# Performance work log

Measured on AMD Instinct MI355X. Metric: run time of the kernel, lower is better.

The kernel has to match this reference:

```python
"""Hybrid decoder block: parallel multi-scale causal pooling mixer and native sparse attention (NSA),
merged by per-channel sigmoid gates (Griffin-style), followed by one output projection.

Inputs: x (BATCH, SEQ, D_MODEL) float32 plus per-layer parameters stacked over DEPTH.
Output: (BATCH, SEQ, D_MODEL) = final RMSNorm of the residual stream.
"""
import jax, jax.numpy as jnp
from jax import lax
import numpy as np

D_MODEL = 2048
BATCH = 1
SEQ = 8192
DEPTH = 1

POOL_WIDTH = D_MODEL // 2
POOL_WINDOWS = (2, 4, 8, 16)
N_POOL_GROUPS = len(POOL_WINDOWS)
POOL_GROUP = POOL_WIDTH // N_POOL_GROUPS
N_Q_HEADS = 16
N_KV_HEADS = 4
GROUP = N_Q_HEADS // N_KV_HEADS
HEAD_DIM = D_MODEL // N_Q_HEADS
NSA_WIDTH = N_Q_HEADS * HEAD_DIM
KV_WIDTH = N_KV_HEADS * HEAD_DIM
CMP_BLOCK = 32
CMP_STRIDE = 16
CMP_HIDDEN = 2 * HEAD_DIM
SEL_BLOCK = 64
N_SEL = 16
WINDOW = 512
Q_BLOCK = 128
ROPE_THETA = 10000.0
EPS = 1e-6
NEG = -1e30
FORCE = 1e6
N_BRANCHES = 2
IN_SPLITS = (POOL_WIDTH, POOL_WIDTH, NSA_WIDTH, KV_WIDTH, KV_WIDTH, KV_WIDTH, KV_WIDTH,
             KV_WIDTH, KV_WIDTH, NSA_WIDTH, 3 * N_Q_HEADS)
D_IN = sum(IN_SPLITS)


def rmsnorm(x, w):
    xf = x.astype(jnp.float32)
    y = xf * lax.rsqrt(jnp.mean(xf * xf, axis=-1, keepdims=True) + EPS)
    return (y * w.astype(jnp.float32)).astype(x.dtype)


def rope(x, pos):
    half = HEAD_DIM // 2
    inv = ROPE_THETA ** (-jnp.arange(half, dtype=jnp.float32) / half)
    ang = pos.astype(jnp.float32)[:, None] * inv[None, :]
    cos = jnp.cos(ang)[None, :, None, :]
    sin = jnp.sin(ang)[None, :, None, :]
    xf = x.astype(jnp.float32)
    x1, x2 = xf[..., :half], xf[..., half:]
    return jnp.concatenate([x1 * cos - x2 * sin, x2 * cos + x1 * sin], axis=-1).astype(x.dtype)


def pool_mixer(u, mix, scale):
    b, s, _ = u.shape
    ug = u.reshape(b, s, N_POOL_GROUPS, POOL_GROUP)
    uf = ug.astype(jnp.float32)
    c = jnp.pad(jnp.cumsum(uf, axis=1), ((0, 0), (1, 0), (0, 0), (0, 0)))
    t = np.arange(s)
    win = np.array(POOL_WINDOWS)
    lo = np.maximum(t[:, None] + 1 - win[None, :], 0)
    cnt = jnp.asarray(np.minimum(t[:, None] + 1, win[None, :]).astype(np.float32))
    c_lo = c[:, lo, np.arange(N_POOL_GROUPS)[None, :]]
    mean = (c[:, 1:] - c_lo) / cnt[None, :, :, None]
    pooled = (mean - uf).astype(u.dtype)
    z = jnp.einsum("bsgc,gcd->bsgd", pooled, mix).reshape(b, s, POOL_WIDTH)
    return z * scale


def compress(kraw, pe, w1, w2):
    s = kraw.shape[1]
    n_cmp = (s - CMP_BLOCK) // CMP_STRIDE + 1
    idx = np.arange(n_cmp)[:, None] * CMP_STRIDE + np.arange(CMP_BLOCK)[None, :]
    kb = kraw[:, idx] + pe[None, None, :, None, :]
    hdn = jax.nn.silu(jnp.einsum("bnlhd,ldf->bnhf", kb, w1))
    return jnp.einsum("bnhf,fe->bnhe", hdn, w2)


def nsa_attention(q, kc, vc, ks, vs, kw, vw, gates):
    b, s = q.shape[0], q.shape[1]
    n_cmp = kc.shape[1]
    n_blk = s // SEL_BLOCK
    n_sel = min(N_SEL, n_blk)
    scale = HEAD_DIM ** -0.5
    cmp_end = jnp.arange(n_cmp) * CMP_STRIDE + CMP_BLOCK - 1
    ratio = SEL_BLOCK // CMP_STRIDE
    sub = CMP_BLOCK // CMP_STRIDE
    sel_idx = (np.arange(n_blk)[:, None, None] * ratio + np.arange(ratio)[None, :, None]
               - np.arange(sub)[None, None, :]).reshape(n_blk, ratio * sub)
    sel_valid = jnp.asarray((sel_idx >= 0) & (sel_idx < n_cmp))
    sel_idx = np.clip(sel_idx, 0, n_cmp - 1)
    ks_blk = ks.reshape(b, n_blk, SEL_BLOCK, N_KV_HEADS, HEAD_DIM).transpose(0, 3, 1, 2, 4)
    vs_blk = vs.reshape(b, n_blk, SEL_BLOCK, N_KV_HEADS, HEAD_DIM).transpose(0, 3, 1, 2, 4)
    kw_pad = jnp.pad(kw, ((0, 0), (WINDOW, 0), (0, 0), (0, 0)))
    vw_pad = jnp.pad(vw, ((0, 0), (WINDOW, 0), (0, 0), (0, 0)))
    gather = jax.vmap(jax.vmap(lambda kt, ix: kt[ix]))
    jblk = jnp.arange(n_blk)

    def block(i):
        s0 = i * Q_BLOCK
        qb = lax.dynamic_slice_in_dim(q, s0, Q_BLOCK, axis=1)
        gb = lax.dynamic_slice_in_dim(gates, s0, Q_BLOCK, axis=1)
        tpos = s0 + jnp.arange(Q_BLOCK)
        sc = jnp.einsum("bqhgd,bnhd->bhgqn", qb, kc, preferred_element_type=jnp.float32) * scale
        cvalid = cmp_end[None, :] <= tpos[:, None]
        p_c = jnp.where(cvalid, jax.nn.softmax(jnp.where(cvalid, sc, NEG), axis=-1), 0.0)
        o_c = jnp.einsum("bhgqn,bnhe->bqhge", p_c.astype(vc.dtype), vc)
        imp_c = p_c.sum(axis=2)
        imp = jnp.where(sel_valid, imp_c[..., sel_idx], 0.0).sum(-1)
        jt = (tpos // SEL_BLOCK)[:, None]
        forced = (jblk[None, :] == 0) | (jblk[None, :] == jt) | (jblk[None, :] == jt - 1)
        imp = jnp.where(forced, FORCE, imp)
        imp = jnp.where(jblk[None, :] > jt, NEG, imp)
        _, top = lax.top_k(imp, n_sel)
        kg = gather(ks_blk, top)
        vg = gather(vs_blk, top)
        kpos = top[..., None] * SEL_BLOCK + jnp.arange(SEL_BLOCK)
        svalid = kpos <= tpos[None, None, :, None, None]
        ss = jnp.einsum("bqhgd,bhqnld->bhgqnl", qb, kg, preferred_element_type=jnp.float32) * scale
        ss = jnp.where(svalid[:, :, None], ss, NEG)
        p_s = jax.nn.softmax(ss.reshape(ss.shape[:4] + (-1,)), axis=-1).reshape(ss.shape)
        o_s = jnp.einsum("bhgqnl,bhqnle->bqhge", p_s.astype(vg.dtype), vg)
        kwb = lax.dynamic_slice_in_dim(kw_pad, s0, WINDOW + Q_BLOCK, axis=1)
        vwb = lax.dynamic_slice_in_dim(vw_pad, s0, WINDOW + Q_BLOCK, axis=1)
        wpos = s0 - WINDOW + jnp.arange(WINDOW + Q_BLOCK)
        diff = tpos[:, None] - wpos[None, :]
        wvalid = (diff >= 0) & (diff < WINDOW) & (wpos[None, :] >= 0)
        sw = jnp.einsum("bqhgd,bkhd->bhgqk", qb, kwb, preferred_element_type=jnp.float32) * scale
        p_w = jax.nn.softmax(jnp.where(wvalid, sw, NEG), axis=-1)
        o_w = jnp.einsum("bhgqk,bkhe->bqhge", p_w.astype(vwb.dtype), vwb)
        return gb[..., 0:1] * o_c + gb[..., 1:2] * o_s + gb[..., 2:3] * o_w

    out = lax.map(block, jnp.arange(s // Q_BLOCK))
    return out.transpose(1, 0, 2, 3, 4, 5).reshape(b, s, NSA_WIDTH)


def setup_inputs(seed: int = 0) -> dict:
    key = jax.random.key(seed)
    ks = jax.random.split(key, 20)
    f32 = jnp.float32
    nrm = lambda k, shape, fan: jax.random.normal(k, shape, f32) * (fan ** -0.5)
    L = DEPTH
    return {
        "x": jax.random.normal(ks[0], (BATCH, SEQ, D_MODEL), f32),
        "norm_w": 1.0 + 0.05 * jax.random.normal(ks[1], (L, D_MODEL), f32),
        "w_in": nrm(ks[2], (L, D_MODEL, D_IN), D_MODEL),
        "pool_mix": nrm(ks[3], (L, N_POOL_GROUPS, POOL_GROUP, POOL_GROUP), POOL_GROUP),
        "pool_scale": 1.0 + 0.1 * jax.random.normal(ks[4], (L, POOL_WIDTH), f32),
        "cmp_pe_k": 0.1 * jax.random.normal(ks[5], (L, CMP_BLOCK, HEAD_DIM), f32),
        "cmp_w1_k": nrm(ks[6], (L, CMP_BLOCK, HEAD_DIM, CMP_HIDDEN), CMP_BLOCK * HEAD_DIM),
        "cmp_w2_k": nrm(ks[7], (L, CMP_HIDDEN, HEAD_DIM), CMP_HIDDEN),
        "cmp_pe_v": 0.1 * jax.random.normal(ks[8], (L, CMP_BLOCK, HEAD_DIM), f32),
        "cmp_w1_v": nrm(ks[9], (L, CMP_BLOCK, HEAD_DIM, CMP_HIDDEN), CMP_BLOCK * HEAD_DIM),
        "cmp_w2_v": nrm(ks[10], (L, CMP_HIDDEN, HEAD_DIM), CMP_HIDDEN),
        "w_pool_out": nrm(ks[11], (L, POOL_WIDTH, D_MODEL), POOL_WIDTH),
        "w_nsa_out": nrm(ks[12], (L, NSA_WIDTH, D_MODEL), NSA_WIDTH),
        "w_merge": nrm(ks[13], (L, D_MODEL, N_BRANCHES * D_MODEL), D_MODEL),
        "b_merge": 0.01 * jax.random.normal(ks[14], (L, N_BRANCHES * D_MODEL), f32),
        "w_out": nrm(ks[15], (L, D_MODEL, D_MODEL), D_MODEL),
        "final_norm_w": 1.0 + 0.05 * jax.random.normal(ks[16], (D_MODEL,), f32),
    }


def reference(x, norm_w, w_in, pool_mix, pool_scale, cmp_pe_k, cmp_w1_k, cmp_w2_k,
              cmp_pe_v, cmp_w1_v, cmp_w2_v, w_pool_out, w_nsa_out, w_merge, b_merge,
              w_out, final_norm_w):
    b, s, _ = x.shape
    pos = jnp.arange(s)
    n_cmp = (s - CMP_BLOCK) // CMP_STRIDE + 1
    cmp_pos = jnp.arange(n_cmp) * CMP_STRIDE + CMP_BLOCK - 1
    split_at = np.cumsum(IN_SPLITS)[:-1].tolist()
    for layer in range(DEPTH):
        h = rmsnorm(x, norm_w[layer])
        proj = h @ w_in[layer]
        (u_pool, g_pool, q, kc_raw, vc_raw, k_sel, v_sel, k_win, v_win,
         g_nsa, g_br) = jnp.split(proj, split_at, axis=-1)
        y_pool = pool_mixer(u_pool, pool_mix[layer], pool_scale[layer]) * jax.nn.silu(g_pool)
        y_a = y_pool @ w_pool_out[layer]
        heads = lambda t, n: t.reshape(b, s, n, HEAD_DIM)
        qh = rope(heads(q, N_Q_HEADS), pos).reshape(b, s, N_KV_HEADS, GROUP, HEAD_DIM)
        kc = rope(compress(heads(kc_raw, N_KV_HEADS), cmp_pe_k[layer], cmp_w1_k[layer],
                           cmp_w2_k[layer]), cmp_pos)
        vc = compress(heads(vc_raw, N_KV_HEADS), cmp_pe_v[layer], cmp_w1_v[layer], cmp_w2_v[layer])
        ksh = rope(heads(k_sel, N_KV_HEADS), pos)
        kwh = rope(heads(k_win, N_KV_HEADS), pos)
        gates = jax.nn.sigmoid(g_br).reshape(b, s, N_KV_HEADS, GROUP, 3)
        o_nsa = nsa_attention(qh, kc, vc, ksh, heads(v_sel, N_KV_HEADS), kwh,
                              heads(v_win, N_KV_HEADS), gates)
        y_b = (o_nsa * jax.nn.silu(g_nsa)) @ w_nsa_out[layer]
        gm = jax.nn.sigmoid(h @ w_merge[layer] + b_merge[layer]).reshape(b, s, N_BRANCHES, D_MODEL)
        merged = gm[:, :, 0] * y_a + gm[:, :, 1] * y_b
        x = x + merged @ w_out[layer]
    return rmsnorm(x, final_norm_w)
```

## Files before the change

### kernel.hip

```cpp
#include <hip/hip_runtime.h>
#include <cstdio>
#include <cstdint>

#define LAS __attribute__((address_space(3)))
#define GAS __attribute__((address_space(1)))
typedef unsigned short bf16_t;
typedef short bf16x8 __attribute__((ext_vector_type(8)));
typedef short s16x4 __attribute__((ext_vector_type(4)));
typedef float f32x4 __attribute__((ext_vector_type(4)));
typedef float f32x16 __attribute__((ext_vector_type(16)));
typedef unsigned u32x4 __attribute__((ext_vector_type(4)));
typedef unsigned u32x2 __attribute__((ext_vector_type(2)));
typedef float f32x2_t __attribute__((ext_vector_type(2)));
typedef __bf16 bf16x2_t __attribute__((ext_vector_type(2)));

#ifndef EXP_QKT2
#define EXP_QKT2 0
#endif
#ifndef DUP_PHASE
#define DUP_PHASE -1
#endif
#ifndef N_LAUNCHES_PER_PHASE
#define N_LAUNCHES_PER_PHASE 0
#endif
// ... 31 lines not shown
constexpr int RING_BYTES = 131072;
constexpr int LDSCTL_OFF = RING_BYTES, MISC_OFF = LDSCTL_OFF + 320;
constexpr int LDS_BYTES = 147456;
constexpr int NWAVES = 8;

#define LDS_WAIT() asm volatile("s_waitcnt lgkmcnt(0)" ::: "memory")
#define VM_WAIT() asm volatile("s_waitcnt vmcnt(0)" ::: "memory")

__device__ __forceinline__ unsigned cvtpk(float lo, float hi) { f32x2_t v = {lo, hi}; bf16x2_t b = __builtin_convertvector(v, bf16x2_t); return __builtin_bit_cast(unsigned, b); }
__device__ __forceinline__ float bf2f(unsigned short h) { return __builtin_bit_cast(float, (unsigned)h << 16); }
__device__ __forceinline__ float bflo(unsigned w) { return __builtin_bit_cast(float, w << 16); }
__device__ __forceinline__ float bfhi(unsigned w) { return __builtin_bit_cast(float, w & 0xffff0000u); }
__device__ __forceinline__ float sigmoidf_(float x) { return __builtin_amdgcn_rcpf(1.0f + __expf(-x)); }
__device__ __forceinline__ float siluf_(float x) { return x * __builtin_amdgcn_rcpf(1.0f + __expf(-x)); }
__device__ __forceinline__ int otid() { int t = threadIdx.x; asm volatile("" : "+v"(t)); return t; }
__device__ __forceinline__ int crow(int r, int hi) { return (r & 3) + 8 * (r >> 2) + 4 * hi; }
__device__ __forceinline__ float wave_sum(float v) {
#pragma unroll
    for (int o = 1; o < 64; o <<= 1) v += __shfl_xor(v, o);
    return v;
}

#define XB_TMO      128
#define XB_XCNT(j)  (256  + 64 * (j))
#define XB_XSUB(j)  (1280 + 64 * (j))
#define XB_XGEN(j)  (2304 + 64 * (j))
#define XB_TOP      3328
#define XB_TOPGEN   3392
#define XCD_BAR_WORDS 3456
#define XB_SPIN_CAP (1u << 18)
// ... 150 lines not shown
    }
    PG8_WAIT_V(0);
    if constexpr (!ALIGN_EPI) { if (wr == 0) PG8_BAR; }
    PG8_BAR;
#undef PG8_SA
#undef PG8_SB
#undef PG8_STAGE
#undef PG8_LDA
#undef PG8_LDB
#undef PG8_MMA
#undef PG8_WAIT_V
#undef PG8_WAIT_L
#undef PG8_BAR
#undef PG8_SCHED
}
}

typedef f32x4 Acc[2][2][4][2];
__device__ __forceinline__ u32x4 pack8(f32x4 a, f32x4 b) { u32x4 w; w.x = cvtpk(a[0], a[1]); w.y = cvtpk(a[2], a[3]); w.z = cvtpk(b[0], b[1]); w.w = cvtpk(b[2], b[3]); return w; }
__device__ __forceinline__ void unpack8(u32x4 w, f32x4& a, f32x4& b) { a = (f32x4){bflo(w.x), bfhi(w.x), bflo(w.y), bfhi(w.y)}; b = (f32x4){bflo(w.z), bfhi(w.z), bflo(w.w), bfhi(w.w)}; }

struct EpiInProj {
    unsigned char* ws; bf16_t* gm; const float* bmerge;
    __device__ __forceinline__ void operator()(const Acc& acc, const pg8::Unit& u, int wr, int wc, int fr, int fq) const {
        const int pn = u.pn;
        bf16_t* dst; int ldc, cb, mode; size_t bjs = 128;
        if (pn < 4)       { dst = (bf16_t*)(ws + WS_U);   ldc = 1024; cb = pn * 256;        mode = 0; }
        else if (pn < 8)  { dst = (bf16_t*)(ws + WS_GP);  ldc = 1024; cb = (pn - 4) * 256;  mode = 1; }
        else if (pn < 16) { dst = (bf16_t*)(ws + WS_Q);   ldc = 2048; cb = (pn - 8) * 256;  mode = 3; }
        else if (pn < 28) { const int k = (pn - 16) >> 1; dst = (bf16_t*)(ws + WS_KCR + (size_t)k * (8 * MiB)); ldc = 512; cb = ((pn - 16) & 1) * 256; mode = (k == 2 || k == 4) ? 3 : 0;
// ... 24 lines not shown
                        o1[2] = v1[2] * cs0[3] - v1[3] * sn0[3]; o1[3] = v1[3] * cs0[3] + v1[2] * sn0[3];
                        v0 = o0; v1 = o1;
                    }
                    *(u32x4*)(rowp + bj * bjs) = pack8(v0, v1);
                }
            }
    }
};
struct EpiYa {
    bf16_t* yag; const bf16_t* gm;
    __device__ __forceinline__ void operator()(const Acc& acc, const pg8::Unit& u, int wr, int wc, int fr, int fq) const {
        const int row0 = u.pm * 256 + wr * 64 + fr, col0 = u.pn * 256 + wc * 32 + 8 * fq;
#pragma unroll
        for (int ai = 0; ai < 2; ++ai)
#pragma unroll
            for (int m = 0; m < 4; ++m) { const size_t r = (size_t)(row0 + ai * 128 + m * 16);
#pragma unroll
                for (int bj = 0; bj < 2; ++bj) { f32x4 g0, g1; unpack8(*(const u32x4*)(gm + r * 4096 + col0 + bj * 128), g0, g1);
                    *(u32x4*)(yag + r * 2048 + col0 + bj * 128) = pack8(acc[ai][bj][m][0] * g0, acc[ai][bj][m][1] * g1); } }
    }
};
struct EpiYb {
    bf16_t* merged; const bf16_t* yag; const bf16_t* gm;
    __device__ __forceinline__ void operator()(const Acc& acc, const pg8::Unit& u, int wr, int wc, int fr, int fq) const {
        const int row0 = u.pm * 256 + wr * 64 + fr, col0 = u.pn * 256 + wc * 32 + 8 * fq;
#pragma unroll
        for (int ai = 0; ai < 2; ++ai)
#pragma unroll
            for (int m = 0; m < 4; ++m) { const size_t r = (size_t)(row0 + ai * 128 + m * 16);
#pragma unroll
                for (int bj = 0; bj < 2; ++bj) { f32x4 g0, g1, y0, y1; unpack8(*(const u32x4*)(gm + r * 4096 + 2048 + col0 + bj * 128), g0, g1);
                    unpack8(*(const u32x4*)(yag + r * 2048 + col0 + bj * 128), y0, y1);
                    *(u32x4*)(merged + r * 2048 + col0 + bj * 128) = pack8(y0 + acc[ai][bj][m][0] * g0, y1 + acc[ai][bj][m][1] * g1); } }
    }
};
constexpr int NSPLIT = 8;
struct EpiSlab {
    float* slab;
    __device__ __forceinline__ void operator()(const Acc& acc, const pg8::Unit& u, int wr, int wc, int fr, int fq) const {
        float* base = slab + ((size_t)((u.pm >> 3) * NSPLIT + u.pn) * 2048 + (size_t)(u.pm & 7) * 256 + wr * 64 + fr) * 256 + wc * 32 + 8 * fq;
#pragma unroll
        for (int ai = 0; ai < 2; ++ai)
#pragma unroll
            for (int m = 0; m < 4; ++m)
#pragma unroll
                for (int bj = 0; bj < 2; ++bj) { float* p = base + (size_t)(ai * 128 + m * 16) * 256 + bj * 128; *(f32x4*)p = acc[ai][bj][m][0]; *(f32x4*)(p + 4) = acc[ai][bj][m][1]; }
    }
};
// ... 78 lines not shown
            const int g = it >> 8, d0 = ((it >> 5) & 7) * 32, kin0 = (it & 31) * 64;
            f32x16 acc0 = f32x16{}, acc1 = f32x16{};
            const float* ap = mix + (size_t)g * 65536 + (size_t)(8 * hh) * 256 + d0 + r;
            const float* bp0 = win + (size_t)(kin0 + r) * 9264 + g * 256 + 8 * hh; const float* bp1 = bp0 + (size_t)32 * 9264;
#pragma unroll 4
            for (int k = 0; k < 16; ++k) {
                f32x4 a0, a1;
#pragma unroll
                for (int j = 0; j < 4; ++j) { a0[j] = ap[(size_t)(k * 16 + j) * 256]; a1[j] = ap[(size_t)(k * 16 + 4 + j) * 256]; }
                const u32x4 af = pack8(a0, a1), b0 = pack8(*(const f32x4*)(bp0 + k * 16), *(const f32x4*)(bp0 + k * 16 + 4)), b1 = pack8(*(const f32x4*)(bp1 + k * 16), *(const f32x4*)(bp1 + k * 16 + 4));
                acc0 = __builtin_amdgcn_mfma_f32_32x32x16_bf16(__builtin_bit_cast(bf16x8, af), __builtin_bit_cast(bf16x8, b0), acc0, 0, 0, 0);
                acc1 = __builtin_amdgcn_mfma_f32_32x32x16_bf16(__builtin_bit_cast(bf16x8, af), __builtin_bit_cast(bf16x8, b1), acc1, 0, 0, 0);
            }
#pragma unroll
            for (int e = 0; e < 16; ++e) { int ee = e; asm volatile("" : "+v"(ee)); bf16_t* rowp = WC + (size_t)(g * 256 + d0 + crow(ee, hh)) * 2048 + kin0 + r;
                const float v0 = acc0[e], v1 = acc1[e], n0_ = __shfl_xor(v0, 1), n1_ = __shfl_xor(v1, 1);
                if ((r & 1) == 0) { *(unsigned*)rowp = cvtpk(v0, n0_); *(unsigned*)(rowp + 32) = cvtpk(v1, n1_); } }
        }
    }
    for (int i = gw * 64 + lane; i < 53248; i += NGW * 64) *(GAS u32x4*)(ws + WS_WCAT + (size_t)13360 * 4096 + (size_t)i * 16) = (u32x4){0u, 0u, 0u, 0u};
    {
        const float* x = a.in[0]; const float* nw = a.in[1]; bf16_t* H = (bf16_t*)(ws + WS_H);
        f32x4 wv[8];
#pragma unroll
        for (int j = 0; j < 8; ++j) wv[j] = *((const f32x4*)nw + lane + 64 * j);
        for (int m = gw; m < S; m += NGW) {
            const f32x4* xr = (const f32x4*)(x + (size_t)m * DM) + lane; f32x4 v[8]; float s = 0.f;
#pragma unroll
            for (int j = 0; j < 8; ++j) { v[j] = xr[64 * j]; s += (v[j][0] * v[j][0] + v[j][1] * v[j][1]) + (v[j][2] * v[j][2] + v[j][3] * v[j][3]); }
            const float rstd = 1.0f / sqrtf(wave_sum(s) * (1.f / DM) + EPS);
            u32x2* o = (u32x2*)(H + (size_t)m * DM) + lane;
// ... 173 lines not shown
__device__ __forceinline__ void pv_tile(f32x16* o, int vb0, bf16x8 pa0, bf16x8 pa1, bf16x8 pa2, bf16x8 pa3) {
#define TRRD(dst, off) asm volatile("ds_read_b64_tr_b16 %0, %1 offset:%2" : "=&v"(dst) : "v"(vb0), "i"(off) : "memory")
#define PV_D0(d0) do { s16x4 l0, l1, l2, l3, h0, h1, h2, h3; constexpr int b_ = v_rd_off(d0, 0, 0); \
        TRRD(l0, b_); TRRD(h0, b_ + 2048); TRRD(l1, b_ + 4096); TRRD(h1, b_ + 6144); TRRD(l2, b_ + 8192); TRRD(h2, b_ + 10240); TRRD(l3, b_ + 12288); TRRD(h3, b_ + 14336); \
        asm volatile("s_waitcnt lgkmcnt(0)" ::: "memory"); SBAR();   \
        o[d0] = __builtin_amdgcn_mfma_f32_32x32x16_bf16(pa0, (bf16x8){l0[0], l0[1], l0[2], l0[3], h0[0], h0[1], h0[2], h0[3]}, o[d0], 0, 0, 0);   \
        o[d0] = __builtin_amdgcn_mfma_f32_32x32x16_bf16(pa1, (bf16x8){l1[0], l1[1], l1[2], l1[3], h1[0], h1[1], h1[2], h1[3]}, o[d0], 0, 0, 0);   \
        o[d0] = __builtin_amdgcn_mfma_f32_32x32x16_bf16(pa2, (bf16x8){l2[0], l2[1], l2[2], l2[3], h2[0], h2[1], h2[2], h2[3]}, o[d0], 0, 0, 0);   \
        o[d0] = __builtin_amdgcn_mfma_f32_32x32x16_bf16(pa3, (bf16x8){l3[0], l3[1], l3[2], l3[3], h3[0], h3[1], h3[2], h3[3]}, o[d0], 0, 0, 0); } while (0)
    PV_D0(0); PV_D0(1); PV_D0(2); PV_D0(3);
#undef PV_D0
#undef TRRD
}

enum { M_C1 = 0, M_C2 = 1, M_S = 2, M_W = 3 };
struct RowState { float m, l; };
template <int MODE>
__device__ __forceinline__ void attn_pass(LAS unsigned char* lds, const bf16_t* Kp, const bf16_t* Vp, int ld, int j_lo, int j_hi, const bf16x8* qr, int t, int Tq, const u32x4 sel,
                                          RowState& st, float invl, f32x16* o, bool do_imp) {
    constexpr bool HASV = MODE != M_C1;
    const int tid = otid(), wid = __builtin_amdgcn_readfirstlane(tid >> 6), lane = tid & 63, r32 = lane & 31, hi = lane >> 5;
    LAS unsigned char* V_lds = lds + L_V; LAS unsigned char* K_lds = lds + L_K;
    LAS float* wsf = (LAS float*)(lds + L_WS) + wid * 64; LAS float* al_l = wsf + 32;
    const int sr = tid >> 4, sc = (tid & 15) * 8, vst0 = v_st(sr, sc), vst1 = v_st(32 + sr, sc), kws = KSWZ(sr, sc * 2);
    const int vb0 = (int)(uintptr_t)V_lds + v_rd_base(lane);
    const int NT = j_hi - j_lo;
    bf16x8 st_k0, st_k1, st_v0, st_v1;
    float m_reg = st.m, l_reg = st.l;
#define SLOAD(j) do { const size_t k0_ = (size_t)(j) * 64; st_k0 = *(const bf16x8*)(Kp + (k0_ + sr) * ld + sc); st_k1 = *(const bf16x8*)(Kp + (k0_ + 32 + sr) * ld + sc); \
        if (HASV) { st_v0 = *(const bf16x8*)(Vp + (k0_ + sr) * ld + sc); st_v1 = *(const bf16x8*)(Vp + (k0_ + 32 + sr) * ld + sc); } } while (0)
#define SWRITE(kof, vof) do { *(LAS bf16x8*)(K_lds + (kof) + kws) = st_k0; *(LAS bf16x8*)(K_lds + (kof) + kws + 32 * 256) = st_k1; \
        if (HASV) { *(LAS bf16x8*)(V_lds + (vof) + vst0) = st_v0; *(LAS bf16x8*)(V_lds + (vof) + vst1) = st_v1; } } while (0)
    const bool late = HASV && wid >= 4;
    bf16x8 pa0, pa1, pa2, pa3;
    SLOAD(j_lo); SWRITE(0, 0);
    __syncthreads();
    int kof = 0, vof = 0, vprev = 0;
    for (int idx = 0; idx < NT; ++idx) {
        const int j = j_lo + idx, kb = j * 64;
        if (idx + 1 < NT) SLOAD(j + 1);
        if (HASV && late && idx > 0) { SBAR(); pv_tile(o, vb0 + vprev, pa0, pa1, pa2, pa3); SBAR(); }
        f32x16 p0, p1; qkt(p0, p1, K_lds + kof, r32, hi, qr);
#if EXP_QKT2
        asm volatile("" : "+v"(p0), "+v"(p1)); SBAR(); qkt(p0, p1, K_lds + kof, r32, hi, qr);
#endif
        if (MODE == M_C1 || MODE == M_C2) { const int nmax1 = ((t - 31) >> 4) + 1; mask_range(p0, p1, kb + 4 * hi, (unsigned)(nmax1 > 0 ? nmax1 : 0)); }
        else if (MODE == M_S) { if (j == Tq) mask_range(p0, p1, kb + 4 * hi, (unsigned)(t + 1));
                                else { const unsigned w_ = (j >> 5) == 0 ? sel.x : (j >> 5) == 1 ? sel.y : (j >> 5) == 2 ? sel.z : sel.w; mask_row(p0, p1, ((w_ >> (j & 31)) & 1u) != 0u); } }
        else { if (j == Tq || j + 8 <= Tq) mask_range(p0, p1, kb + 4 * hi - (t - 511), 512u); }
        if (MODE == M_C1) { const float pmax = rowmax32(p0, p1); const float mn = fmaxf(m_reg, pmax); const float alpha = __builtin_amdgcn_exp2f((m_reg - mn) * C2); m_reg = mn;
// ... 23 lines not shown
            if (__any(alpha < 1.f)) { if (hi == 0) al_l[r32] = alpha; asm volatile("s_waitcnt lgkmcnt(0)" ::: "memory");
#pragma unroll
                for (int d_ = 0; d_ < 4; ++d_)
#pragma unroll
                    for (int r = 0; r < 16; ++r) o[d_][r] *= al_l[crow(r, hi)]; } }
        if (HASV && !late) { SBAR(); pv_tile(o, vb0 + vof, pa0, pa1, pa2, pa3); }
        const int kn = kof ^ SHM_K, vn = (vof == 2 * SHM_V) ? 0 : vof + SHM_V;
        if (idx + 1 < NT) { SWRITE(kn, vn); }
        __syncthreads();
        vprev = vof; kof = kn; vof = vn;
    }
    if (HASV) { if (late) { SBAR(); pv_tile(o, vb0 + vprev, pa0, pa1, pa2, pa3); } __syncthreads(); }
    st.m = m_reg; st.l = l_reg;
#undef SLOAD
#undef SWRITE
}

template <int MODE>
__device__ __forceinline__ void branch_out(LAS unsigned char* lds, const f32x16* o, float rowscale, bf16_t* onsa_w, const bf16_t* gn_w) {
    const int tid = otid(), wid = __builtin_amdgcn_readfirstlane(tid >> 6), lane = tid & 63, r32 = lane & 31, hi = lane >> 5;
    LAS float* li_l = (LAS float*)(lds + L_WS) + wid * 64;
    if (hi == 0) li_l[r32] = rowscale; asm volatile("s_waitcnt lgkmcnt(0)" ::: "memory");
    LAS unsigned* stg = (LAS unsigned*)(lds + wid * 8192);
#pragma unroll
    for (int r = 0; r < 16; ++r) { const int orow = crow(r, hi); const float sc = li_l[orow];
#pragma unroll
        for (int d0 = 0; d0 < 4; ++d0) { const float v = o[d0][r] * sc; const float vn = __shfl_xor(v, 1);
            if ((r32 & 1) == 0) stg[orow * 64 + d0 * 16 + (r32 >> 1)] = cvtpk(v, vn); } }
    asm volatile("s_waitcnt lgkmcnt(0)" ::: "memory");
    u32x4 val[8], prev[8], gq[8];
#pragma unroll
    for (int i = 0; i < 8; ++i) val[i] = *(const LAS u32x4*)(stg + (i * 4 + (lane >> 4)) * 64 + (lane & 15) * 4);
    int rb = lane >> 4; asm volatile("" : "+v"(rb));
    bf16_t* gp_ = onsa_w + (size_t)rb * 2048 + (lane & 15) * 8; const bf16_t* gg_ = gn_w + (size_t)rb * 2048 + (lane & 15) * 8;
    if (MODE >= 1) {
#pragma unroll
        for (int i = 0; i < 8; ++i) prev[i] = *(const u32x4*)(gp_ + (size_t)i * 4 * 2048); }
    if (MODE == 2) {
#pragma unroll
        for (int i = 0; i < 8; ++i) gq[i] = *(const u32x4*)(gg_ + (size_t)i * 4 * 2048); }
#pragma unroll
    for (int i = 0; i < 8; ++i) { u32x4 w = val[i];
// ... 5 lines not shown
}

__device__ __forceinline__ void attn_unit(LAS unsigned char* lds, unsigned char* ws, int h, int Tq) {
    const int tid = otid(), wid = __builtin_amdgcn_readfirstlane(tid >> 6), lane = tid & 63, r32 = lane & 31, hi = lane >> 5;
    const int g = wid >> 1, tl = (wid & 1) * 32 + r32, t = Tq * 64 + tl, hq = 4 * h + g;
    const bf16_t* Q = (const bf16_t*)(ws + WS_Q); const bf16_t* GBR = (const bf16_t*)(ws + WS_GBR);
    bf16_t* onsa_w = (bf16_t*)(ws + WS_ONSA) + (size_t)(Tq * 64 + (wid & 1) * 32) * 2048 + hq * 128; const bf16_t* gn_w = (const bf16_t*)(ws + WS_GN) + (size_t)(Tq * 64 + (wid & 1) * 32) * 2048 + hq * 128;
    bf16x8 qr[8];
#pragma unroll
    for (int d0 = 0; d0 < 8; ++d0) qr[d0] = *(const bf16x8*)(Q + (size_t)t * 2048 + hq * 128 + d0 * 16 + hi * 8);
    const float g_c = bf2f(GBR[(size_t)t * 256 + hq * 3 + 0]), g_s = bf2f(GBR[(size_t)t * 256 + hq * 3 + 1]), g_w = bf2f(GBR[(size_t)t * 256 + hq * 3 + 2]);
    const bool big = Tq >= 16;
    LAS unsigned* IMP = (LAS unsigned*)(lds + L_IMP);
    if (big) { for (int i = tid; i < 64 * IMP_LD; i += 512) IMP[i] = 0u; }
    const u32x4 nosel = {0u, 0u, 0u, 0u};
    f32x16 o[4];
    {
        const bf16_t* Kc = (const bf16_t*)(ws + WS_KC) + (size_t)h * 512 * 128; const bf16_t* Vc = (const bf16_t*)(ws + WS_VC) + (size_t)h * 512 * 128;
        const int ntc = ((4 * Tq + 2) >> 6) + 1;
        RowState stc{-1e30f, 0.f};
        attn_pass<M_C1>(lds, Kc, Vc, 128, 0, ntc, qr, t, Tq, nosel, stc, 0.f, o, false);
        const float invl = stc.l > 0.f ? 1.0f / stc.l : 0.f;
#pragma unroll
        for (int d = 0; d < 4; ++d) o[d] = f32x16{};
        attn_pass<M_C2>(lds, Kc, Vc, 128, 0, ntc, qr, t, Tq, nosel, stc, invl, o, big);
        branch_out<0>(lds, o, g_c, onsa_w, gn_w);
    }
    {
        LAS unsigned short* SELM = (LAS unsigned short*)(lds + L_SELM);
        int tok = tid >> 3, sub = tid & 7; asm volatile("" : "+v"(tok), "+v"(sub));
        unsigned bits = 0u;
        if (big) {
            unsigned kv[16];
#pragma unroll
            for (int e = 0; e < 16; ++e) { const int j = sub * 16 + e; const unsigned v = IMP[tok * IMP_LD + j]; kv[e] = (j >= 1 && j <= Tq - 2) ? v + 1u : 0u; }
            for (int round = 0; round < 13; ++round) {
                unsigned bv = kv[0]; int bj = 0;
#pragma unroll
                for (int e = 1; e < 16; ++e) { const bool gt = kv[e] > bv; bv = gt ? kv[e] : bv; bj = gt ? e : bj; }
                bj += sub * 16;
#pragma unroll
                for (int sh = 1; sh < 8; sh <<= 1) { const unsigned ov = __shfl_xor(bv, sh); const int oj = __shfl_xor(bj, sh);
                    const bool take = (ov > bv) || (ov == bv && oj < bj); bv = take ? ov : bv; bj = take ? oj : bj; }
                const int we = (bv != 0u && (bj >> 4) == sub) ? (bj & 15) : -1;
#pragma unroll
                for (int e = 0; e < 16; ++e) { const bool hit = (we == e); bits |= hit ? (1u << e) : 0u; kv[e] = hit ? 0u : kv[e]; }
            }
#pragma unroll
            for (int e = 0; e < 16; ++e) { const int j = sub * 16 + e; if (j == 0 || j == Tq - 1 || j == Tq) bits |= 1u << e; }
        } else {
#pragma unroll
            for (int e = 0; e < 16; ++e) { const int j = sub * 16 + e; if (j <= Tq) bits |= 1u << e; }
        }
        SELM[tok * 8 + sub] = (unsigned short)bits;
        __syncthreads();
    }
    const u32x4 sel = *(const LAS u32x4*)(lds + L_SELM + tl * 16);
    {
        RowState sts{-1e30f, 0.f};
#pragma unroll
        for (int d = 0; d < 4; ++d) o[d] = f32x16{};
        attn_pass<M_S>(lds, (const bf16_t*)(ws + WS_KS) + h * 128, (const bf16_t*)(ws + WS_VS) + h * 128, 512, 0, Tq + 1, qr, t, Tq, sel, sts, 0.f, o, false);
        branch_out<1>(lds, o, sts.l > 0.f ? g_s / sts.l : 0.f, onsa_w, gn_w);
    }
    {
        RowState stw{-1e30f, 0.f};
#pragma unroll
        for (int d = 0; d < 4; ++d) o[d] = f32x16{};
        attn_pass<M_W>(lds, (const bf16_t*)(ws + WS_KW) + h * 128, (const bf16_t*)(ws + WS_VW) + h * 128, 512, Tq >= 8 ? Tq - 8 : 0, Tq + 1, qr, t, Tq, sel, stw, 0.f, o, false);
        branch_out<2>(lds, o, stw.l > 0.f ? g_w / stw.l : 0.f, onsa_w, gn_w);
    }
    __syncthreads();
}
#undef KSWZ
#undef SBAR
}

constexpr int NPHASE = 8;
__global__ void __launch_bounds__(NWAVES * 64, 2) mega_fwd(Args args) {
    extern __shared__ __attribute__((aligned(16))) unsigned char lds[];
    Frame F;
    F.lds = (LAS unsigned char*)lds;
    F.tid = threadIdx.x; F.lane = F.tid & 63; F.wave = __builtin_amdgcn_readfirstlane(F.tid >> 6);
    F.G = gridDim.x; { const int bx = blockIdx.x; F.vcu = (F.G % 8 == 0) ? (bx % 8) * (F.G / 8) + bx / 8 : bx; }
    volatile LAS unsigned* MISC = (volatile LAS unsigned*)(F.lds + MISC_OFF);
    unsigned char* ws = args.ws;
    for (int u = F.tid; u < (LDS_BYTES - LDSCTL_OFF) / 4; u += NWAVES * 64) ((LAS unsigned*)(F.lds + LDSCTL_OFF))[u] = 0u;
// ... 18 lines not shown
          const int base = full < F.G ? full : 0; if ((int)blockIdx.x >= base) p1_late_weights(F, args, ((int)blockIdx.x - base) * NWAVES + F.wave, (F.G - base) * NWAVES); }
    } SEAM(1);
    for (int rep_ = 0; rep_ < (DUP_PHASE == 2 ? 2 : 1); ++rep_) if (IN(2)) { if (rep_) xcd_barrier(bar);
        pg8::Gemm g{(const bf16_t*)(ws + WS_KCR), (const bf16_t*)(ws + WS_W1KT), 2048, 4096, 4096 / NSPLIT};
        pg8::StaticOrder So; So.init(16 * 256, NSPLIT * 256, F.G, (int)blockIdx.x);
        EpiSlab E{(float*)(ws + WS_SLAB)};
        pg8::AddrCmp AD{(4096 / NSPLIT) / 64};
        pg8::gemm_phase<EpiSlab, false>(F.lds, g, So, E, AD);
        { const int base = F.G > So.nwg ? So.nwg : 0; if ((int)blockIdx.x >= base) p2_ypool(F, ws, args.in[4], ((int)blockIdx.x - base) * NWAVES + F.wave, (F.G - base) * NWAVES); }
        if (blockIdx.x == F.G - 1) { const float* b1p = (const float*)(ws + WS_B1P); float* b1 = (float*)(ws + WS_B1); const int t = F.tid; float s = 0.f;
            for (int c = 0; c < 64; ++c) s += b1p[((t >> 8) * 64 + c) * 256 + (t & 255)];
            b1[t] = s; }
    } SEAM(2);
    for (int rep_ = 0; rep_ < (DUP_PHASE == 3 ? 2 : 1); ++rep_) if (IN(3)) { if (rep_) xcd_barrier(bar);
        p3_compress2(F, ws, (int)blockIdx.x, F.G);
        pg8::Gemm g{(const bf16_t*)(ws + WS_H + 16 * MiB), (const bf16_t*)(ws + WS_WPOT), 1024, 1024, 1024};
        pg8::StaticOrder So; So.init(S, 2048, F.G, (int)blockIdx.x);
        EpiYa E{(bf16_t*)(ws + WS_YAG), GM};
        pg8::AddrAffine AD{(size_t)256 * 1024 * 2, (size_t)256 * 1024 * 2};
        pg8::gemm_phase<EpiYa, false>(F.lds, g, So, E, AD);
    } SEAM(3);
    for (int rep_ = 0; rep_ < (DUP_PHASE == 5 ? 2 : 1); ++rep_) if (IN(5)) { if (rep_) xcd_barrier(bar);
        for (int p = F.vcu; p < 256; p += F.G) {
#pragma unroll 1
            for (int i = 0; i < 2; ++i) { const int h = p >> 6, x = p & 63; nsa::attn_unit(F.lds, ws, h, i ? x : 127 - x); } }
    } SEAM(5);
    for (int rep_ = 0; rep_ < (DUP_PHASE == 6 ? 2 : 1); ++rep_) if (IN(6)) { if (rep_) xcd_barrier(bar);
        pg8::Gemm g{(const bf16_t*)(ws + WS_ONSA), (const bf16_t*)(ws + WS_WNOT), 2048, 2048, 2048}; pg8::AddrAffine AD{(size_t)256 * 2048 * 2, (size_t)256 * 2048 * 2};
        pg8::StaticOrder So; So.init(S, 2048, F.G, (int)blockIdx.x);
        EpiYb E{(bf16_t*)(ws + WS_H), (const bf16_t*)(ws + WS_YAG), GM};
        pg8::gemm_phase<EpiYb, false>(F.lds, g, So, E, AD);
    } SEAM(6);
    for (int rep_ = 0; rep_ < (DUP_PHASE == 7 ? 2 : 1); ++rep_) if (IN(7)) { if (rep_) xcd_barrier(bar);
        pg8::Gemm g{(const bf16_t*)(ws + WS_H), (const bf16_t*)(ws + WS_WOT), 2048, 2048, 2048}; pg8::AddrAffine AD{(size_t)256 * 2048 * 2, (size_t)256 * 2048 * 2};
        pg8::StaticOrder So; So.init(S, 2048, F.G, (int)blockIdx.x);
        EpiOut E{args.out, args.in[0], (float*)(ws + WS_SSQ), args.in[16], (unsigned*)(ws + WS_CTL), F.lds};
        pg8::gemm_phase<EpiOut, true>(F.lds, g, So, E, AD);
    }
#undef IN
#undef SEAM
}

extern "C" void kernel_launch(void* const* d_in, const int* in_sizes, int n_in, void* d_out, int out_size, void* d_ws, size_t ws_size, hipStream_t stream) {
    static int grid = 0;
    if (grid == 0) {
        if (n_in != 17 || in_sizes[0] != S * DM || out_size != S * DM || ws_size < WS_END) { fprintf(stderr, "kernel_launch: unexpected shapes (n_in %d, in0 %d, out %d, ws %zu); nothing launched\n", n_in, n_in > 0 ? in_sizes[0] : -1, out_size, ws_size); grid = -1; return; }
// ... 19 lines not shown
```

Measured before the change: 1.129 ms.

## Fuse pool-out and NSA-out GEMMs into one tile pass; prefetch attention stages

Moves the y_pool output-projection GEMM out of phase 3 into phase 6. A new gemm_phase2 runs it and the NSA output-projection GEMM back to back on the same output tile, carrying the prefetch pipeline across the two and writing y_a then the merged result from the same unit. The attention unit now prefetches the first K/V tile of the next pass while the previous branch finishes, and drops a trailing __syncthreads. Several cross-lane shuffles are replaced with DPP moves. The cost is extra complexity and a vmcnt wait between the two epilogues, and phase 3 is left nearly empty.

Measured after the change: 1.098 ms. 1.03x faster.

```diff
diff --git a/kernel.hip b/kernel.hip
--- a/kernel.hip
+++ b/kernel.hip
@@ -69,6 +69,10 @@
 __device__ __forceinline__ float sigmoidf_(float x) { return __builtin_amdgcn_rcpf(1.0f + __expf(-x)); }
 __device__ __forceinline__ float siluf_(float x) { return x * __builtin_amdgcn_rcpf(1.0f + __expf(-x)); }
 __device__ __forceinline__ int otid() { int t = threadIdx.x; asm volatile("" : "+v"(t)); return t; }
+__device__ __forceinline__ unsigned dpp_x1(unsigned v) { return __builtin_amdgcn_update_dpp(0u, v, 0xB1, 0xF, 0xF, false); }
+__device__ __forceinline__ unsigned dpp_x2(unsigned v) { return __builtin_amdgcn_update_dpp(0u, v, 0x4E, 0xF, 0xF, false); }
+__device__ __forceinline__ unsigned dpp_m8(unsigned v) { return __builtin_amdgcn_update_dpp(0u, v, 0x141, 0xF, 0xF, false); }
+__device__ __forceinline__ float dpp_x1f(float v) { return __uint_as_float(dpp_x1(__float_as_uint(v))); }
 __device__ __forceinline__ int crow(int r, int hi) { return (r & 3) + 8 * (r >> 2) + 4 * hi; }
 __device__ __forceinline__ float wave_sum(float v) {
 #pragma unroll
@@ -249,6 +253,95 @@
 #undef PG8_BAR
 #undef PG8_SCHED
 }
+template <class Epi>
+__device__ __forceinline__ void gemm_phase2(LAS unsigned char* lds, const Gemm g0, const Gemm g1, const StaticOrder& S, const Epi& E) {
+    const int tid = otid(), wid = __builtin_amdgcn_readfirstlane(tid >> 6), lane = tid & 63, wr = wid >> 2, wc = wid & 3, fr = lane & 15, fq = lane >> 4;
+#define PG8_MKOFF(vA, vB, G) do { _Pragma("unroll") for (int i_ = 0; i_ < 2; ++i_) { int R_, C_; stage_rc(tid * 16 + i_ * 8192, R_, C_); const int Rb_ = (R_ & ~31) + perm32(R_ & 31); \
+        (vA)[i_] = (unsigned)(R_ * (G).lda + C_) * 2u; (vB)[i_] = (unsigned)(Rb_ * (G).ldb + C_) * 2u; } } while (0)
+    const size_t kstep = (size_t)(BK * 2);
+    const size_t hA0 = (size_t)HALF * g0.lda * 2, hB0 = (size_t)HALF * g0.ldb * 2, hA1 = (size_t)HALF * g1.lda * 2, hB1 = (size_t)HALF * g1.ldb * 2;
+    const unsigned ldsw = (unsigned)wid * 1024u;
+    const int aoff = lds_byte(wr * 64 + fr, fq * 8), boff = lds_byte(wc * 32 + fr, fq * 8);
+#define PG8_SA(b, h) (((b) * 2 + (h)) * HTB)
+#define PG8_SB(b, h) ((4 + (b) * 2 + (h)) * HTB)
+#define PG8_STAGE(bufoff, gbase, voff) do { _Pragma("unroll") for (int _i = 0; _i < 2; ++_i) \
+        __builtin_amdgcn_global_load_lds((const unsigned*)((const char*)(gbase) + (voff)[_i]), (LAS unsigned*)(lds + (bufoff) + ldsw + _i * 8192), 16, 0, 0); } while (0)
+#define PG8_LDA(dst, b, h) do { _Pragma("unroll") for (int m = 0; m < 4; ++m) _Pragma("unroll") for (int k = 0; k < 2; ++k) dst[m][k] = *(const LAS bf16x8*)(lds + PG8_SA(b, h) + aoff + m * 2048 + k * 1024); } while (0)
+#define PG8_LDB(dst, b, h) do { _Pragma("unroll") for (int n = 0; n < 2; ++n) _Pragma("unroll") for (int k = 0; k < 2; ++k) dst[n][k] = *(const LAS bf16x8*)(lds + PG8_SB(b, h) + boff + n * 2048 + k * 1024); } while (0)
+#define PG8_MMA(ai, bj, At, Bt) do { __builtin_amdgcn_s_setprio(1); _Pragma("unroll") for (int m = 0; m < 4; ++m) _Pragma("unroll") for (int n = 0; n < 2; ++n) _Pragma("unroll") for (int k = 0; k < 2; ++k) \
+        acc[ai][bj][m][n] = __builtin_amdgcn_mfma_f32_16x16x32_bf16(Bt[n][k], At[m][k], acc[ai][bj][m][n], 0, 0, 0); __builtin_amdgcn_s_setprio(0); } while (0)
+#define PG8_WAIT_V(n) asm volatile("s_waitcnt vmcnt(" #n ")" ::: "memory")
+#define PG8_WAIT_L(n) asm volatile("s_waitcnt lgkmcnt(" #n ")" ::: "memory")
+#define PG8_BAR __builtin_amdgcn_s_barrier()
+#define PG8_SCHED __builtin_amdgcn_sched_barrier(0)
+    Unit cur; int kind = 0;
+    if (!S.next(0, cur)) return;
+    f32x4 acc[2][2][4][2];
+#pragma unroll
+    for (int a = 0; a < 2; ++a)
+#pragma unroll
+        for (int b = 0; b < 2; ++b)
+#pragma unroll
+            for (int m = 0; m < 4; ++m)
+#pragma unroll
+                for (int n = 0; n < 2; ++n) acc[a][b][m][n] = (f32x4){0.f, 0.f, 0.f, 0.f};
+    bf16x8 At[4][2], B0[2][2], B1[2][2];
+    const char* cA = (const char*)g0.A + (size_t)cur.pm * (2 * hA0); const char* cB = (const char*)g0.Bt + (size_t)cur.pn * (2 * hB0);
+    unsigned voffA[2], voffB[2]; PG8_MKOFF(voffA, voffB, g0); size_t hA = hA0, hB = hB0;
+    PG8_STAGE(PG8_SB(0, 0), cB, voffB); PG8_STAGE(PG8_SB(0, 1), cB + hB, voffB); PG8_STAGE(PG8_SA(0, 0), cA, voffA); PG8_STAGE(PG8_SA(0, 1), cA + hA, voffA);
+    if (wr == 1) PG8_BAR;
+    PG8_WAIT_V(2); PG8_BAR;
+    PG8_STAGE(PG8_SB(1, 0), cB + kstep, voffB); PG8_STAGE(PG8_SA(1, 0), cA + kstep, voffA); PG8_STAGE(PG8_SB(1, 1), cB + hB + kstep, voffB);
+    PG8_WAIT_V(6); PG8_BAR;
+    for (;;) {
+        const bool has_next = kind == 0;
+        const int nt = (kind == 0 ? g0.K : g1.K) / BK;
+        const char* nA = has_next ? (const char*)g1.A + (size_t)cur.pm * (2 * hA1) : cA; const char* nB = has_next ? (const char*)g1.Bt + (size_t)cur.pn * (2 * hB1) : cB;
+        for (int t = 0; t < nt; t += 2) {
+            const bool last = (t == nt - 2);
+            const char* a1 = cA + (size_t)(t + 1) * kstep;
+            const char* a2 = last ? nA : cA + (size_t)(t + 2) * kstep; const char* b2 = last ? nB : cB + (size_t)(t + 2) * kstep;
+            const char* a3 = a2 + kstep; const char* b3 = b2 + kstep;
+            const bool sw = last && has_next;
+            unsigned voffAn[2] = {voffA[0], voffA[1]}, voffBn[2] = {voffB[0], voffB[1]}; if (sw) PG8_MKOFF(voffAn, voffBn, g1);
+            const size_t hAn = sw ? hA1 : hA, hBn = sw ? hB1 : hB;
+            PG8_LDB(B0, 0, 0); PG8_LDB(B1, 0, 1); PG8_SCHED; PG8_LDA(At, 0, 0); PG8_STAGE(PG8_SA(1, 1), a1 + hA, voffA);
+            PG8_WAIT_V(8); PG8_WAIT_L(0); PG8_BAR; PG8_MMA(0, 0, At, B0); PG8_MMA(0, 1, At, B1); PG8_BAR; PG8_SCHED;
+            PG8_LDA(At, 0, 1); PG8_STAGE(PG8_SB(0, 0), b2, voffBn); PG8_STAGE(PG8_SB(0, 1), b2 + hBn, voffBn); PG8_STAGE(PG8_SA(0, 0), a2, voffAn);
+            PG8_WAIT_V(8); PG8_WAIT_L(0); PG8_BAR; PG8_MMA(1, 0, At, B0); PG8_MMA(1, 1, At, B1); PG8_BAR; PG8_SCHED;
+            PG8_LDB(B0, 1, 0); PG8_LDB(B1, 1, 1); PG8_SCHED; PG8_LDA(At, 1, 0); PG8_STAGE(PG8_SA(0, 1), a2 + hAn, voffAn);
+            PG8_WAIT_V(8); PG8_WAIT_L(0); PG8_BAR; PG8_MMA(0, 0, At, B0); PG8_MMA(0, 1, At, B1); PG8_BAR; PG8_SCHED;
+            PG8_LDA(At, 1, 1); PG8_STAGE(PG8_SB(1, 0), b3, voffBn); PG8_STAGE(PG8_SB(1, 1), b3 + hBn, voffBn); PG8_STAGE(PG8_SA(1, 0), a3, voffAn);
+            PG8_WAIT_V(8); PG8_WAIT_L(0); PG8_BAR; PG8_MMA(1, 0, At, B0); PG8_MMA(1, 1, At, B1); PG8_BAR; PG8_SCHED;
+        }
+        if (wr == 0) PG8_BAR;
+        E(acc, cur, kind, wr, wc, fr, fq);
+        if (!has_next) break;
+#pragma unroll
+        for (int a = 0; a < 2; ++a)
+#pragma unroll
+            for (int b = 0; b < 2; ++b)
+#pragma unroll
+                for (int m = 0; m < 4; ++m)
+#pragma unroll
+                    for (int n = 0; n < 2; ++n) acc[a][b][m][n] = (f32x4){0.f, 0.f, 0.f, 0.f};
+        cA = nA; cB = nB; kind = 1; PG8_MKOFF(voffA, voffB, g1); hA = hA1; hB = hB1;
+        if (wr == 1) PG8_BAR;
+    }
+    PG8_WAIT_V(0);
+    PG8_BAR;
+#undef PG8_SA
+#undef PG8_SB
+#undef PG8_STAGE
+#undef PG8_LDA
+#undef PG8_LDB
+#undef PG8_MMA
+#undef PG8_WAIT_V
+#undef PG8_WAIT_L
+#undef PG8_BAR
+#undef PG8_SCHED
+#undef PG8_MKOFF
+}
 }
 
 typedef f32x4 Acc[2][2][4][2];
@@ -303,7 +396,7 @@
 #pragma unroll
         for (int ai = 0; ai < 2; ++ai)
 #pragma unroll
-            for (int m = 0; m < 4; ++m) { const size_t r = (size_t)(row0 + ai * 128 + m * 16);
+            for (int m = 0; m < 4; ++m) { int ro_ = ai * 128 + m * 16; asm volatile("" : "+v"(ro_)); const size_t r = (size_t)(row0 + ro_);
 #pragma unroll
                 for (int bj = 0; bj < 2; ++bj) { f32x4 g0, g1; unpack8(*(const u32x4*)(gm + r * 4096 + col0 + bj * 128), g0, g1);
                     *(u32x4*)(yag + r * 2048 + col0 + bj * 128) = pack8(acc[ai][bj][m][0] * g0, acc[ai][bj][m][1] * g1); } }
@@ -316,11 +409,17 @@
 #pragma unroll
         for (int ai = 0; ai < 2; ++ai)
 #pragma unroll
-            for (int m = 0; m < 4; ++m) { const size_t r = (size_t)(row0 + ai * 128 + m * 16);
+            for (int m = 0; m < 4; ++m) { int ro_ = ai * 128 + m * 16; asm volatile("" : "+v"(ro_)); const size_t r = (size_t)(row0 + ro_);
 #pragma unroll
                 for (int bj = 0; bj < 2; ++bj) { f32x4 g0, g1, y0, y1; unpack8(*(const u32x4*)(gm + r * 4096 + 2048 + col0 + bj * 128), g0, g1);
                     unpack8(*(const u32x4*)(yag + r * 2048 + col0 + bj * 128), y0, y1);
                     *(u32x4*)(merged + r * 2048 + col0 + bj * 128) = pack8(y0 + acc[ai][bj][m][0] * g0, y1 + acc[ai][bj][m][1] * g1); } }
+    }
+};
+struct EpiYaYb {
+    EpiYa ya; EpiYb yb;
+    __device__ __forceinline__ void operator()(const Acc& acc, const pg8::Unit& u, int kind, int wr, int wc, int fr, int fq) const {
+        if (kind == 0) { ya(acc, u, wr, wc, fr, fq); asm volatile("s_waitcnt vmcnt(0)" ::: "memory"); } else yb(acc, u, wr, wc, fr, fq);
     }
 };
 constexpr int NSPLIT = 8;
@@ -429,7 +528,7 @@
             }
 #pragma unroll
             for (int e = 0; e < 16; ++e) { int ee = e; asm volatile("" : "+v"(ee)); bf16_t* rowp = WC + (size_t)(g * 256 + d0 + crow(ee, hh)) * 2048 + kin0 + r;
-                const float v0 = acc0[e], v1 = acc1[e], n0_ = __shfl_xor(v0, 1), n1_ = __shfl_xor(v1, 1);
+                const float v0 = acc0[e], v1 = acc1[e], n0_ = dpp_x1f(v0), n1_ = dpp_x1f(v1);
                 if ((r & 1) == 0) { *(unsigned*)rowp = cvtpk(v0, n0_); *(unsigned*)(rowp + 32) = cvtpk(v1, n1_); } }
         }
     }
@@ -633,10 +732,16 @@
 }
 
 enum { M_C1 = 0, M_C2 = 1, M_S = 2, M_W = 3 };
+struct Stage { bf16x8 k0, k1, v0, v1; };
+__device__ __forceinline__ void stage_load(Stage& sg, const bf16_t* Kp, const bf16_t* Vp, int ld, int j, bool hasv) {
+    const int tid = otid(), sr = tid >> 4, sc = (tid & 15) * 8; const size_t k0_ = (size_t)j * 64;
+    sg.k0 = *(const bf16x8*)(Kp + (k0_ + sr) * ld + sc); sg.k1 = *(const bf16x8*)(Kp + (k0_ + 32 + sr) * ld + sc);
+    if (hasv) { sg.v0 = *(const bf16x8*)(Vp + (k0_ + sr) * ld + sc); sg.v1 = *(const bf16x8*)(Vp + (k0_ + 32 + sr) * ld + sc); }
+}
 struct RowState { float m, l; };
 template <int MODE>
 __device__ __forceinline__ void attn_pass(LAS unsigned char* lds, const bf16_t* Kp, const bf16_t* Vp, int ld, int j_lo, int j_hi, const bf16x8* qr, int t, int Tq, const u32x4 sel,
-                                          RowState& st, float invl, f32x16* o, bool do_imp) {
+                                          RowState& st, float invl, f32x16* o, bool do_imp, Stage& sg) {
     constexpr bool HASV = MODE != M_C1;
     const int tid = otid(), wid = __builtin_amdgcn_readfirstlane(tid >> 6), lane = tid & 63, r32 = lane & 31, hi = lane >> 5;
     LAS unsigned char* V_lds = lds + L_V; LAS unsigned char* K_lds = lds + L_K;
@@ -644,7 +749,10 @@
     const int sr = tid >> 4, sc = (tid & 15) * 8, vst0 = v_st(sr, sc), vst1 = v_st(32 + sr, sc), kws = KSWZ(sr, sc * 2);
     const int vb0 = (int)(uintptr_t)V_lds + v_rd_base(lane);
     const int NT = j_hi - j_lo;
-    bf16x8 st_k0, st_k1, st_v0, st_v1;
+#define st_k0 sg.k0
+#define st_k1 sg.k1
+#define st_v0 sg.v0
+#define st_v1 sg.v1
     float m_reg = st.m, l_reg = st.l;
 #define SLOAD(j) do { const size_t k0_ = (size_t)(j) * 64; st_k0 = *(const bf16x8*)(Kp + (k0_ + sr) * ld + sc); st_k1 = *(const bf16x8*)(Kp + (k0_ + 32 + sr) * ld + sc); \
         if (HASV) { st_v0 = *(const bf16x8*)(Vp + (k0_ + sr) * ld + sc); st_v1 = *(const bf16x8*)(Vp + (k0_ + 32 + sr) * ld + sc); } } while (0)
@@ -652,7 +760,7 @@
         if (HASV) { *(LAS bf16x8*)(V_lds + (vof) + vst0) = st_v0; *(LAS bf16x8*)(V_lds + (vof) + vst1) = st_v1; } } while (0)
     const bool late = HASV && wid >= 4;
     bf16x8 pa0, pa1, pa2, pa3;
-    SLOAD(j_lo); SWRITE(0, 0);
+    SWRITE(0, 0);
     __syncthreads();
     int kof = 0, vof = 0, vprev = 0;
     for (int idx = 0; idx < NT; ++idx) {
@@ -706,6 +814,10 @@
     st.m = m_reg; st.l = l_reg;
 #undef SLOAD
 #undef SWRITE
+#undef st_k0
+#undef st_k1
+#undef st_v0
+#undef st_v1
 }
 
 template <int MODE>
@@ -717,7 +829,7 @@
 #pragma unroll
     for (int r = 0; r < 16; ++r) { const int orow = crow(r, hi); const float sc = li_l[orow];
 #pragma unroll
-        for (int d0 = 0; d0 < 4; ++d0) { const float v = o[d0][r] * sc; const float vn = __shfl_xor(v, 1);
+        for (int d0 = 0; d0 < 4; ++d0) { const float v = o[d0][r] * sc; const float vn = dpp_x1f(v);
             if ((r32 & 1) == 0) stg[orow * 64 + d0 * 16 + (r32 >> 1)] = cvtpk(v, vn); } }
     asm volatile("s_waitcnt lgkmcnt(0)" ::: "memory");
     u32x4 val[8], prev[8], gq[8];
@@ -753,16 +865,19 @@
     LAS unsigned* IMP = (LAS unsigned*)(lds + L_IMP);
     if (big) { for (int i = tid; i < 64 * IMP_LD; i += 512) IMP[i] = 0u; }
     const u32x4 nosel = {0u, 0u, 0u, 0u};
-    f32x16 o[4];
+    f32x16 o[4]; Stage sg;
     {
         const bf16_t* Kc = (const bf16_t*)(ws + WS_KC) + (size_t)h * 512 * 128; const bf16_t* Vc = (const bf16_t*)(ws + WS_VC) + (size_t)h * 512 * 128;
         const int ntc = ((4 * Tq + 2) >> 6) + 1;
         RowState stc{-1e30f, 0.f};
-        attn_pass<M_C1>(lds, Kc, Vc, 128, 0, ntc, qr, t, Tq, nosel, stc, 0.f, o, false);
+        stage_load(sg, Kc, Vc, 128, 0, false);
+        attn_pass<M_C1>(lds, Kc, Vc, 128, 0, ntc, qr, t, Tq, nosel, stc, 0.f, o, false, sg);
+        stage_load(sg, Kc, Vc, 128, 0, true);
         const float invl = stc.l > 0.f ? 1.0f / stc.l : 0.f;
 #pragma unroll
         for (int d = 0; d < 4; ++d) o[d] = f32x16{};
-        attn_pass<M_C2>(lds, Kc, Vc, 128, 0, ntc, qr, t, Tq, nosel, stc, invl, o, big);
+        attn_pass<M_C2>(lds, Kc, Vc, 128, 0, ntc, qr, t, Tq, nosel, stc, invl, o, big, sg);
+        stage_load(sg, (const bf16_t*)(ws + WS_KS) + h * 128, (const bf16_t*)(ws + WS_VS) + h * 128, 512, 0, true);
         branch_out<0>(lds, o, g_c, onsa_w, gn_w);
     }
     {
@@ -779,7 +894,7 @@
                 for (int e = 1; e < 16; ++e) { const bool gt = kv[e] > bv; bv = gt ? kv[e] : bv; bj = gt ? e : bj; }
                 bj += sub * 16;
 #pragma unroll
-                for (int sh = 1; sh < 8; sh <<= 1) { const unsigned ov = __shfl_xor(bv, sh); const int oj = __shfl_xor(bj, sh);
+                for (int st_ = 0; st_ < 3; ++st_) { const unsigned ov = st_ == 0 ? dpp_x1(bv) : st_ == 1 ? dpp_x2(bv) : dpp_m8(bv); const int oj = (int)(st_ == 0 ? dpp_x1((unsigned)bj) : st_ == 1 ? dpp_x2((unsigned)bj) : dpp_m8((unsigned)bj));
                     const bool take = (ov > bv) || (ov == bv && oj < bj); bv = take ? ov : bv; bj = take ? oj : bj; }
                 const int we = (bv != 0u && (bj >> 4) == sub) ? (bj & 15) : -1;
 #pragma unroll
@@ -799,17 +914,17 @@
         RowState sts{-1e30f, 0.f};
 #pragma unroll
         for (int d = 0; d < 4; ++d) o[d] = f32x16{};
-        attn_pass<M_S>(lds, (const bf16_t*)(ws + WS_KS) + h * 128, (const bf16_t*)(ws + WS_VS) + h * 128, 512, 0, Tq + 1, qr, t, Tq, sel, sts, 0.f, o, false);
+        attn_pass<M_S>(lds, (const bf16_t*)(ws + WS_KS) + h * 128, (const bf16_t*)(ws + WS_VS) + h * 128, 512, 0, Tq + 1, qr, t, Tq, sel, sts, 0.f, o, false, sg);
+        stage_load(sg, (const bf16_t*)(ws + WS_KW) + h * 128, (const bf16_t*)(ws + WS_VW) + h * 128, 512, Tq >= 8 ? Tq - 8 : 0, true);
         branch_out<1>(lds, o, sts.l > 0.f ? g_s / sts.l : 0.f, onsa_w, gn_w);
     }
     {
         RowState stw{-1e30f, 0.f};
 #pragma unroll
         for (int d = 0; d < 4; ++d) o[d] = f32x16{};
-        attn_pass<M_W>(lds, (const bf16_t*)(ws + WS_KW) + h * 128, (const bf16_t*)(ws + WS_VW) + h * 128, 512, Tq >= 8 ? Tq - 8 : 0, Tq + 1, qr, t, Tq, sel, stw, 0.f, o, false);
+        attn_pass<M_W>(lds, (const bf16_t*)(ws + WS_KW) + h * 128, (const bf16_t*)(ws + WS_VW) + h * 128, 512, Tq >= 8 ? Tq - 8 : 0, Tq + 1, qr, t, Tq, sel, stw, 0.f, o, false, sg);
         branch_out<2>(lds, o, stw.l > 0.f ? g_w / stw.l : 0.f, onsa_w, gn_w);
     }
-    __syncthreads();
 }
 #undef KSWZ
 #undef SBAR
@@ -858,11 +973,6 @@
     } SEAM(2);
     for (int rep_ = 0; rep_ < (DUP_PHASE == 3 ? 2 : 1); ++rep_) if (IN(3)) { if (rep_) xcd_barrier(bar);
         p3_compress2(F, ws, (int)blockIdx.x, F.G);
-        pg8::Gemm g{(const bf16_t*)(ws + WS_H + 16 * MiB), (const bf16_t*)(ws + WS_WPOT), 1024, 1024, 1024};
-        pg8::StaticOrder So; So.init(S, 2048, F.G, (int)blockIdx.x);
-        EpiYa E{(bf16_t*)(ws + WS_YAG), GM};
-        pg8::AddrAffine AD{(size_t)256 * 1024 * 2, (size_t)256 * 1024 * 2};
-        pg8::gemm_phase<EpiYa, false>(F.lds, g, So, E, AD);
     } SEAM(3);
     for (int rep_ = 0; rep_ < (DUP_PHASE == 5 ? 2 : 1); ++rep_) if (IN(5)) { if (rep_) xcd_barrier(bar);
         for (int p = F.vcu; p < 256; p += F.G) {
@@ -870,10 +980,11 @@
             for (int i = 0; i < 2; ++i) { const int h = p >> 6, x = p & 63; nsa::attn_unit(F.lds, ws, h, i ? x : 127 - x); } }
     } SEAM(5);
     for (int rep_ = 0; rep_ < (DUP_PHASE == 6 ? 2 : 1); ++rep_) if (IN(6)) { if (rep_) xcd_barrier(bar);
-        pg8::Gemm g{(const bf16_t*)(ws + WS_ONSA), (const bf16_t*)(ws + WS_WNOT), 2048, 2048, 2048}; pg8::AddrAffine AD{(size_t)256 * 2048 * 2, (size_t)256 * 2048 * 2};
+        pg8::Gemm ga{(const bf16_t*)(ws + WS_H + 16 * MiB), (const bf16_t*)(ws + WS_WPOT), 1024, 1024, 1024};
+        pg8::Gemm gb{(const bf16_t*)(ws + WS_ONSA), (const bf16_t*)(ws + WS_WNOT), 2048, 2048, 2048};
         pg8::StaticOrder So; So.init(S, 2048, F.G, (int)blockIdx.x);
-        EpiYb E{(bf16_t*)(ws + WS_H), (const bf16_t*)(ws + WS_YAG), GM};
-        pg8::gemm_phase<EpiYb, false>(F.lds, g, So, E, AD);
+        EpiYaYb E{EpiYa{(bf16_t*)(ws + WS_YAG), GM}, EpiYb{(bf16_t*)(ws + WS_H), (const bf16_t*)(ws + WS_YAG), GM}};
+        pg8::gemm_phase2<EpiYaYb>(F.lds, ga, gb, So, E);
     } SEAM(6);
     for (int rep_ = 0; rep_ < (DUP_PHASE == 7 ? 2 : 1); ++rep_) if (IN(7)) { if (rep_) xcd_barrier(bar);
         pg8::Gemm g{(const bf16_t*)(ws + WS_H), (const bf16_t*)(ws + WS_WOT), 2048, 2048, 2048}; pg8::AddrAffine AD{(size_t)256 * 2048 * 2, (size_t)256 * 2048 * 2};
```
